# Kernel tuning notes

Hardware: AMD Instinct MI355X
Metric: run time of the kernel (lower is better)

The kernel has to match this reference:

```python
"""Two layers of a hybrid decoder trunk with parallel head groups (Hymba-style).

Each layer: adaLN-modulated pre-RMSNorm -> ONE combined input projection whose
columns are partitioned among three token mixers that all read the same
normalised input:
  A) chunked gMLP spatial gating (4 channel groups x 64, causal 128x128 W_s per group)
  B) mLSTM matrix memory (4 heads x 96, chunkwise-parallel with running-max stabiliser)
  C) stick-breaking attention (6 heads x 64, QK-norm, strictly causal, 128-query blocks)
Every branch is multiplied by its own SiLU gate path, branch outputs are
concatenated over head groups, passed through ONE output projection and added to
the residual stream through an adaLN gate.

Inputs:  x (BATCH, SEQ, D_MODEL), c (BATCH, D_MODEL), per-layer parameters stacked
         along a leading DEPTH axis.
Output:  (BATCH, SEQ, D_MODEL)
"""
import jax, jax.numpy as jnp
from jax import lax
import numpy as np

D_MODEL = 1024
BATCH = 32
SEQ = 2048
DEPTH = 2

CHUNK = 128
D_MIX = D_MODEL
GA_GROUPS = 4
GA_WIDTH = D_MIX // 4
GA_HEAD = GA_WIDTH // GA_GROUPS
MB_HEADS = 4
MB_WIDTH = 3 * D_MIX // 8
MB_HEAD = MB_WIDTH // MB_HEADS
MB_CONV = 4
SC_HEADS = 6
SC_WIDTH = D_MIX - GA_WIDTH - MB_WIDTH
SC_HEAD = SC_WIDTH // SC_HEADS
EPS = 1e-6
IN_SPLITS = (GA_WIDTH,) * 3 + (MB_WIDTH,) * 5 + (MB_HEADS,) * 2 + (SC_WIDTH,) * 4
D_IN = sum(IN_SPLITS)


def rms_norm(x, g):
    xf = x.astype(jnp.float32)
    y = xf * lax.rsqrt(jnp.mean(xf * xf, axis=-1, keepdims=True) + EPS)
    return (y * g.astype(jnp.float32)).astype(x.dtype)


def causal_conv(x, w, b):
    K, S = w.shape[0], x.shape[1]
    xp = jnp.pad(x, ((0, 0), (K - 1, 0), (0, 0)))
    y = b
    for tap in range(K):
        y = y + xp[:, tap:tap + S] * w[tap]
    return y


def spatial_gating_branch(u, v, v_norm_g, w_s, b_s):
    B, S, _ = u.shape
    nc = S // CHUNK
    u = jax.nn.gelu(u)
    v = rms_norm(jax.nn.gelu(v).reshape(B, nc, CHUNK, GA_GROUPS, GA_HEAD), v_norm_g)
    causal = jnp.tril(jnp.ones((CHUNK, CHUNK), dtype=bool))
    w = jnp.where(causal, w_s, 0).astype(v.dtype)
    sp = jnp.einsum('gts,bcsgd->bctgd', w, v) + b_s.T[:, :, None].astype(v.dtype)
    return u * sp.reshape(B, S, GA_WIDTH)


def mlstm_branch(q, k, v, i_raw, f_raw):
    out_dtype = v.dtype
    q, k, v = (a.astype(jnp.float32) for a in (q, k, v))
    B, S, H, d = q.shape
    nc = S // CHUNK
    k = k * (d ** -0.5)
    i_log = i_raw.astype(jnp.float32)
    f_log = jax.nn.log_sigmoid(f_raw.astype(jnp.float32))

    def to_chunks(a):
        a = a.reshape((B, nc, CHUNK, H) + a.shape[3:])
        return jnp.moveaxis(a, (1, 3), (0, 2))

    xs = (to_chunks(q), to_chunks(k), to_chunks(v), to_chunks(i_log), to_chunks(f_log))
    causal = jnp.tril(jnp.ones((CHUNK, CHUNK), dtype=bool))

    def step(carry, inp):
        C, n, m = carry
        qb, kb, vb, ib, lfb = inp
        bcum = jnp.cumsum(lfb, axis=-1)
        d_log = jnp.where(causal, bcum[..., :, None] - bcum[..., None, :] + ib[..., None, :], -jnp.inf)
        inter = bcum + m[..., None]
        m_t = jnp.maximum(inter, jnp.max(d_log, axis=-1))
        w_intra = jnp.exp(d_log - m_t[..., None])
        w_inter = jnp.exp(inter - m_t)
        s = jnp.einsum('bhtd,bhsd->bhts', qb, kb) * w_intra
        num = jnp.einsum('bhts,bhsd->bhtd', s, vb) + w_inter[..., None] * jnp.einsum('bhed,bhtd->bhte', C, qb)
        den = jnp.sum(s, axis=-1) + w_inter * jnp.einsum('bhd,bhtd->bht', n, qb)
        h = num / jnp.maximum(jnp.abs(den), jnp.exp(-m_t))[..., None]
        b_tot = bcum[..., -1]
        log_ws = b_tot[..., None] - bcum + ib
        m_new = jnp.maximum(b_tot + m, jnp.max(log_ws, axis=-1))
        decay = jnp.exp(b_tot + m - m_new)
        ws = jnp.exp(log_ws - m_new[..., None])
        C = decay[..., None, None] * C + jnp.einsum('bhs,bhse,bhsd->bhed', ws, vb, kb)
        n = decay[..., None] * n + jnp.einsum('bhs,bhsd->bhd', ws, kb)
        return (C, n, m_new), h

    init = (jnp.zeros((B, H, d, d), jnp.float32), jnp.zeros((B, H, d), jnp.float32),
            jnp.zeros((B, H), jnp.float32))
    _, hs = lax.scan(step, init, xs)
    h = jnp.moveaxis(hs, (0, 2), (1, 3)).reshape(B, S, H, d)
    return h.astype(out_dtype)


def stick_breaking_branch(q, k, v):
    B, S, H, d = q.shape
    scale = d ** -0.5
    outs = []
    for blk in range(S // CHUNK):
        t0 = blk * CHUNK
        kv_len = t0 + CHUNK
        qb, kb, vb = q[:, t0:kv_len], k[:, :kv_len], v[:, :kv_len]
        z = jnp.einsum('bthd,bshd->bhts', qb, kb).astype(jnp.float32) * scale
        t_idx = t0 + jnp.arange(CHUNK)
        s_idx = jnp.arange(kv_len)
        strict = s_idx[None, :] < t_idx[:, None]
        log_not = jnp.where(strict, jax.nn.log_sigmoid(-z), 0.0)
        suffix = lax.cumsum(log_not, axis=3, reverse=True) - log_not
        a = jnp.where(strict, jnp.exp(jax.nn.log_sigmoid(z) + suffix), 0.0)
        outs.append(jnp.einsum('bhts,bshd->bthd', a.astype(vb.dtype), vb))
    return jnp.concatenate(outs, axis=1)


def hybrid_layer(x, c_act, norm_g, w_ada, b_ada, w_in, ga_v_norm, ga_ws, ga_bs,
                 mb_conv_w, mb_conv_b, mb_b_i, mb_b_f, mb_h_norm, sc_q_norm, sc_k_norm, w_out):
    B, S, _ = x.shape
    shift, scale, gate = jnp.split(c_act @ w_ada + b_ada, 3, axis=-1)
    h = rms_norm(x, norm_g) * (1 + scale[:, None]) + shift[:, None]
    proj = h @ w_in
    offsets = [int(o) for o in np.cumsum(IN_SPLITS)[:-1]]
    (ga_u, ga_v, ga_z, mb_q, mb_k, mb_v, mb_o, mb_z, mb_i, mb_f,
     sc_q, sc_k, sc_v, sc_z) = jnp.split(proj, offsets, axis=-1)

    y_a = spatial_gating_branch(ga_u, ga_v, ga_v_norm, ga_ws, ga_bs) * jax.nn.silu(ga_z)

    qk = jax.nn.silu(causal_conv(jnp.concatenate([mb_q, mb_k], axis=-1), mb_conv_w, mb_conv_b))
    q_b, k_b = jnp.split(qk, 2, axis=-1)
    heads_b = lambda a: a.reshape(B, S, MB_HEADS, MB_HEAD)
    h_b = mlstm_branch(heads_b(q_b), heads_b(k_b), heads_b(mb_v), mb_i + mb_b_i, mb_f + mb_b_f)
    h_b = rms_norm(h_b, mb_h_norm).reshape(B, S, MB_WIDTH)
    y_b = jax.nn.sigmoid(mb_o) * h_b * jax.nn.silu(mb_z)

    heads_c = lambda a: a.reshape(B, S, SC_HEADS, SC_HEAD)
    h_c = stick_breaking_branch(rms_norm(heads_c(sc_q), sc_q_norm), rms_norm(heads_c(sc_k), sc_k_norm),
                                heads_c(sc_v))
    y_c = h_c.reshape(B, S, SC_WIDTH) * jax.nn.silu(sc_z)

    y = jnp.concatenate([y_a, y_b, y_c], axis=-1) @ w_out
    return x + gate[:, None] * y


def setup_inputs(seed: int = 0) -> dict:
    key = jax.random.key(seed)
    ks = jax.random.split(key, 17)
    nrm = lambda k, shape: jax.random.normal(k, shape, jnp.float32)
    D = D_MODEL
    return {
        "x": nrm(ks[0], (BATCH, SEQ, D)),
        "c": nrm(ks[1], (BATCH, D)),
        "norm_g": 1.0 + 0.02 * nrm(ks[2], (DEPTH, D)),
        "w_ada": nrm(ks[3], (DEPTH, D, 3 * D)) * (0.5 * D ** -0.5),
        "b_ada": 0.01 * nrm(ks[4], (DEPTH, 3 * D)),
        "w_in": nrm(ks[5], (DEPTH, D, D_IN)) * D ** -0.5,
        "ga_v_norm": 1.0 + 0.02 * nrm(ks[6], (DEPTH, GA_GROUPS, GA_HEAD)),
        "ga_ws": nrm(ks[7], (DEPTH, GA_GROUPS, CHUNK, CHUNK)) * CHUNK ** -0.5,
        "ga_bs": 1.0 + 0.02 * nrm(ks[8], (DEPTH, GA_GROUPS, CHUNK)),
        "mb_conv_w": nrm(ks[9], (DEPTH, MB_CONV, 2 * MB_WIDTH)) * MB_CONV ** -0.5,
        "mb_conv_b": 0.01 * nrm(ks[10], (DEPTH, 2 * MB_WIDTH)),
        "mb_b_i": 0.1 * nrm(ks[11], (DEPTH, MB_HEADS)),
        "mb_b_f": jnp.linspace(3.0, 6.0, MB_HEADS, dtype=jnp.float32)[None, :] + 0.01 * nrm(ks[12], (DEPTH, MB_HEADS)),
        "mb_h_norm": 1.0 + 0.02 * nrm(ks[13], (DEPTH, MB_HEADS, MB_HEAD)),
        "sc_q_norm": 1.0 + 0.02 * nrm(ks[14], (DEPTH, SC_HEAD)),
        "sc_k_norm": 1.0 + 0.02 * nrm(ks[15], (DEPTH, SC_HEAD)),
        "w_out": nrm(ks[16], (DEPTH, D_MIX, D)) * D_MIX ** -0.5,
    }


def reference(x, c, norm_g, w_ada, b_ada, w_in, ga_v_norm, ga_ws, ga_bs, mb_conv_w, mb_conv_b,
              mb_b_i, mb_b_f, mb_h_norm, sc_q_norm, sc_k_norm, w_out):
    c_act = jax.nn.silu(c)
    for l in range(DEPTH):
        x = hybrid_layer(x, c_act, norm_g[l], w_ada[l], b_ada[l], w_in[l], ga_v_norm[l], ga_ws[l],
                         ga_bs[l], mb_conv_w[l], mb_conv_b[l], mb_b_i[l], mb_b_f[l], mb_h_norm[l],
                         sc_q_norm[l], sc_k_norm[l], w_out[l])
    return x
```

## Files before the change

### kernel.hip

```cpp
#include <hip/hip_runtime.h>
#include <hip/hip_cooperative_groups.h>
#include <cstdio>
#include <cstdint>
namespace cg = cooperative_groups;
#ifndef ONE_LAUNCH
#define ONE_LAUNCH 1
#endif
namespace pg8 {
#define PG8_LAS __attribute__((address_space(3)))
typedef unsigned short bf16_t;
typedef short bf16x8 __attribute__((ext_vector_type(8)));
typedef float f32x4 __attribute__((ext_vector_type(4)));
typedef unsigned u32x4 __attribute__((ext_vector_type(4)));
constexpr int BM = 256, BK = 64, HALF = 128, HTB = HALF * BK * 2  , STAGE_BYTES = 8 * HTB, NXCD = 8, WGM = 8;

__host__ __device__ __forceinline__ int lds_byte(int r, int c) { const int st = (r >> 4) * 2 + (c >> 5), rr = r & 15, cc = c & 31, ob = rr * 64 + cc * 2; return st * 1024 + (ob ^ (((ob >> 9) & 1) << 5)); }
__host__ __device__ __forceinline__ void stage_rc(int b, int& R, int& C) { const int st = b / 1024, sb = b % 1024, swz = sb ^ (((sb >> 9) & 1) << 5); R = (st >> 1) * 16 + swz / 64; C = (st & 1) * 32 + (swz % 64) / 2; }
__host__ __device__ __forceinline__ int perm32(int rho) { const int n = rho >> 4, i = rho & 15; return 8 * (i >> 2) + 4 * n + (i & 3); }

struct Unit { int pm, pn; };
struct Gemm { const bf16_t* A; const bf16_t* Bt; int M, N, K; };

struct StaticOrder {
    int nM, nN, nwg, G, c;
// ... 315 lines not shown
        for (int k = 0; k < 128; k += 4) {
            const float w0 = wp[(size_t)k * 3072], w1 = wp[(size_t)(k + 1) * 3072], w2 = wp[(size_t)(k + 2) * 3072], w3 = wp[(size_t)(k + 3) * 3072];
#pragma unroll
            for (int b = 0; b < 32; ++b) { const f32x4 cv = *(const LAS f32x4*)(cs + b * 1024 + kbase + k); acc[b] += cv[0] * w0 + cv[1] * w1 + cv[2] * w2 + cv[3] * w3; }
        }
        __syncthreads();
        LAS float* part = (LAS float*)lds;
#pragma unroll
        for (int b = 0; b < 32; ++b) part[(wid * 32 + b) * 64 + lane] = acc[b];
        __syncthreads();
        {
            const int nn = tid & 63, bg = tid >> 6;
#pragma unroll
            for (int bb = 0; bb < 4; ++bb) { const int b = bg * 4 + bb; float s = 0.f;
#pragma unroll
                for (int w = 0; w < 8; ++w) s += part[(w * 32 + b) * 64 + nn];
                mod[((size_t)l * 32 + b) * 3072 + nb * 64 + nn] = s + b_ada[l * 3072 + nb * 64 + nn]; }
        }
    }
    __syncthreads();
    LAS float* scr = (LAS float*)(lds + wid * 16384);
    int gw = blockIdx.x * 8 + wid, NGW = gridDim.x * 8;
    if (gridDim.x >= 192) { if (blockIdx.x < 96) return; gw -= 96 * 8; NGW -= 96 * 8; }
    constexpr int I_IN = 16 * (NPJ / 32), I_OUT = 16 * (DM / 32);
    for (int it = gw; it < 2 * (I_IN + I_OUT); it += NGW) {
        int r = it;
        if (r < 2 * I_IN) { const int l = r / I_IN; r -= l * I_IN; p0_transpose_item<true>(w_in + (size_t)l * DM * DIN, DIN, win_t + (size_t)l * WIN_ELEMS, scr, r, NPJ / 32, lane); }
        else { r -= 2 * I_IN; const int l = r / I_OUT; r -= l * I_OUT; p0_transpose_item<false>(w_out + (size_t)l * WOUT_ELEMS, DM, wout_t + (size_t)l * WOUT_ELEMS, scr, r, DM / 32, lane); }
    }
}

__device__ __forceinline__ void p1_phase(const float* xin, const float* g, const float* modl, bf16* H, int wid, int lane) {
    const int gw = blockIdx.x * 8 + wid, NGW = gridDim.x * 8;
    for (int base = gw * 32; base < MTOK; base += NGW * 32) {
        const int b = base >> 11;
        f32x4 gs[4], sh[4];
#pragma unroll
        for (int j = 0; j < 4; ++j) { const int k = 4 * lane + 256 * j;
            const f32x4 gg = *(const f32x4*)(g + k), sc = *(const f32x4*)(modl + (size_t)b * 3072 + 1024 + k);
            gs[j] = gg * (sc + 1.0f); sh[j] = *(const f32x4*)(modl + (size_t)b * 3072 + k); }
        for (int r = 0; r < 32; ++r) {
            const float* xr = xin + (size_t)(base + r) * DM + 4 * lane;
            f32x4 v[4]; float s = 0.f;
#pragma unroll
            for (int j = 0; j < 4; ++j) { v[j] = *(const f32x4*)(xr + 256 * j); s += (v[j][0] * v[j][0] + v[j][1] * v[j][1]) + (v[j][2] * v[j][2] + v[j][3] * v[j][3]); }
            const float rs = __builtin_amdgcn_rsqf(wave_sum(s) * (1.0f / DM) + EPSN);
            bf16* orow = H + (size_t)(base + r) * DM + 4 * lane;
#pragma unroll
            for (int j = 0; j < 4; ++j) { const f32x4 o = v[j] * rs * gs[j] + sh[j]; v2u w; w.x = pk2(o[0], o[1]); w.y = pk2(o[2], o[3]); *(v2u*)(orow + 256 * j) = w; }
        }
    }
}

__device__ __forceinline__ void attn_unit(LAS unsigned char* lds, const bf16* P, bf16* Y, const float* gq, const float* gk, int b, int h, int qb, int tid, int wid, int lane) {
    LAS bf16* Ks = (LAS bf16*)lds;
    LAS bf16* Vt = (LAS bf16*)(lds + 18432);
    volatile LAS int* flags = (volatile LAS int*)(lds + 35840);
    const int tq = lane & 15, quad = lane >> 4;
    const size_t row0 = (size_t)b * SEQ;
    const int t0 = qb * 128, t = t0 + 16 * wid + tq;
    const int sr = tid >> 3, dc = tid & 7, srv = tid & 127, dcv = tid >> 7;
    const bf16* kbase = P + (row0 + sr) * NPJ + PSK + h * 64 + 8 * dc;
    const bf16* vbase = P + (row0 + srv) * NPJ + PSV + h * 64 + 8 * dcv;
    v4u kwn[2], vwn[2];
    {
        const size_t adv = (size_t)(128 * qb) * NPJ;
        kwn[0] = *(const v4u*)(kbase + adv); kwn[1] = *(const v4u*)(kbase + adv + (size_t)64 * NPJ);
        vwn[0] = *(const v4u*)(vbase + adv); vwn[1] = *(const v4u*)(vbase + adv + 32);
    }
    bf16x8 Bq0, Bq1;
    {
        const bf16* qp = P + (row0 + t) * NPJ + PSQ + h * 64;
        const v4u q0 = *(const v4u*)(qp + 8 * quad), q1 = *(const v4u*)(qp + 32 + 8 * quad);
        float qf[16];
#pragma unroll
        for (int i = 0; i < 4; ++i) { qf[2 * i] = blo(q0[i]); qf[2 * i + 1] = bhi(q0[i]); qf[8 + 2 * i] = blo(q1[i]); qf[9 + 2 * i] = bhi(q1[i]); }
        float ss = 0.f;
#pragma unroll
        for (int i = 0; i < 16; ++i) ss += qf[i] * qf[i];
        ss += __shfl_xor(ss, 16); ss += __shfl_xor(ss, 32);
        const float rs = __builtin_amdgcn_rsqf(ss * (1.0f / 64.0f) + EPSN) * (0.125f * LOG2E);
        const f32x4 g0 = *(const f32x4*)(gq + 8 * quad), g1 = *(const f32x4*)(gq + 8 * quad + 4), g2 = *(const f32x4*)(gq + 32 + 8 * quad), g3 = *(const f32x4*)(gq + 36 + 8 * quad);
#pragma unroll
        for (int i = 0; i < 4; ++i) { qf[i] *= rs * g0[i]; qf[4 + i] *= rs * g1[i]; qf[8 + i] *= rs * g2[i]; qf[12 + i] *= rs * g3[i]; }
        Bq0 = mk8(pk2(qf[0], qf[1]), pk2(qf[2], qf[3]), pk2(qf[4], qf[5]), pk2(qf[6], qf[7]));
        Bq1 = mk8(pk2(qf[8], qf[9]), pk2(qf[10], qf[11]), pk2(qf[12], qf[13]), pk2(qf[14], qf[15]));
    }
    v2u zwp[4];
    {
        const bf16* zp = P + (row0 + t) * NPJ + PSZ + h * 64 + 4 * quad;
#pragma unroll
        for (int dt = 0; dt < 4; ++dt) zwp[dt] = *(const v2u*)(zp + 16 * dt);
    }
    f32x4 O[4];
#pragma unroll
    for (int i = 0; i < 4; ++i) O[i] = (f32x4){0.f, 0.f, 0.f, 0.f};
    float R = 1.0f;
    bool wdone = false;
    if (tid < 3) flags[tid] = 0;
    const int tg = 8 * qb + wid;
    const f32x4 gk0 = *(const f32x4*)(gk + 8 * dc), gk1 = *(const f32x4*)(gk + 8 * dc + 4);
    int it = 0;
    for (int kt = qb; kt >= 0; --kt, ++it) {
        {
            v4u kw[2], vw[2];
            kw[0] = kwn[0]; kw[1] = kwn[1]; vw[0] = vwn[0]; vw[1] = vwn[1];
            if (kt > 0) {
                const size_t adv = (size_t)(128 * (kt - 1)) * NPJ;
                kwn[0] = *(const v4u*)(kbase + adv); kwn[1] = *(const v4u*)(kbase + adv + (size_t)64 * NPJ);
                vwn[0] = *(const v4u*)(vbase + adv); vwn[1] = *(const v4u*)(vbase + adv + 32);
            }
#pragma unroll
            for (int hf = 0; hf < 2; ++hf) {
                float kf[8];
#pragma unroll
                for (int i = 0; i < 4; ++i) { kf[2 * i] = blo(kw[hf][i]); kf[2 * i + 1] = bhi(kw[hf][i]); }
                float ss = 0.f;
#pragma unroll
                for (int i = 0; i < 8; ++i) ss += kf[i] * kf[i];
                ss += __shfl_xor(ss, 1); ss += __shfl_xor(ss, 2); ss += __shfl_xor(ss, 4);
                const float rs = __builtin_amdgcn_rsqf(ss * (1.0f / 64.0f) + EPSN);
#pragma unroll
                for (int i = 0; i < 4; ++i) { kf[i] *= rs * gk0[i]; kf[4 + i] *= rs * gk1[i]; }
                v4u o; o.x = pk2(kf[0], kf[1]); o.y = pk2(kf[2], kf[3]); o.z = pk2(kf[4], kf[5]); o.w = pk2(kf[6], kf[7]);
                *(LAS v4u*)(Ks + (sr + 64 * hf) * 72 + 8 * dc) = o;
#pragma unroll
                for (int i = 0; i < 4; ++i) { Vt[(8 * (dcv + 4 * hf) + 2 * i) * 136 + srv] = (bf16)(vw[hf][i] & 0xffffu); Vt[(8 * (dcv + 4 * hf) + 2 * i + 1) * 136 + srv] = (bf16)(vw[hf][i] >> 16); }
            }
        }
        if (tid == 0) flags[(it + 1) % 3] = 0;
        LBAR();
        if (!wdone) {
#pragma unroll
            for (int p = 3; p >= 0; --p) {
                if (8 * kt + 2 * p <= tg && !wdone) {
                    float av[2][4];
#pragma unroll
                    for (int u = 1; u >= 0; --u) {
                        const int st = 2 * p + u, sg = 8 * kt + st;
                        if (sg > tg) {
#pragma unroll
                            for (int j = 0; j < 4; ++j) av[u][j] = 0.f;
                        } else {
                            const bf16x8 a0 = *(const LAS bf16x8*)(Ks + (16 * st + tq) * 72 + 8 * quad), a1 = *(const LAS bf16x8*)(Ks + (16 * st + tq) * 72 + 32 + 8 * quad);
                            f32x4 z = (f32x4){0.f, 0.f, 0.f, 0.f};
                            z = mfma16(a0, Bq0, z); z = mfma16(a1, Bq1, z);
                            float r[4], be[4];
#pragma unroll
                            for (int j = 0; j < 4; ++j) { const float e = fexp2(fminf(z[j], 80.f)); const float rr = frcp(1.0f + e); r[j] = rr; be[j] = e * rr; }
                            if (sg == tg) {
                                int tql = tq; asm volatile("" : "+v"(tql));
#pragma unroll
                                for (int j = 0; j < 4; ++j) if (4 * quad + j >= tql) { r[j] = 1.0f; be[j] = 0.f; }
                            }
                            const float x2 = r[3], x1 = x2 * r[2], x0 = x1 * r[1], T = x0 * r[0];
                            const float A_ = __shfl_xor(T, 16), Bp = T * A_, Cc = __shfl_xor(Bp, 32);
                            const float Xq = quad == 3 ? 1.0f : (quad == 2 ? A_ : (quad == 1 ? Cc : A_ * Cc));
                            const float Yv = Xq * R;
                            av[u][3] = be[3] * Yv; av[u][2] = be[2] * (x2 * Yv); av[u][1] = be[1] * (x1 * Yv); av[u][0] = be[0] * (x0 * Yv);
                            R *= Bp * Cc;
                        }
                    }
                    const bf16x8 Bf = mk8(pk2(av[0][0], av[0][1]), pk2(av[0][2], av[0][3]), pk2(av[1][0], av[1][1]), pk2(av[1][2], av[1][3]));
#pragma unroll
                    for (int dt = 0; dt < 4; ++dt) {
                        const v2u lo = *(const LAS v2u*)(Vt + (16 * dt + tq) * 136 + 32 * p + 4 * quad), hi = *(const LAS v2u*)(Vt + (16 * dt + tq) * 136 + 32 * p + 16 + 4 * quad);
                        O[dt] = mfma16(mk8(lo.x, lo.y, hi.x, hi.y), Bf, O[dt]);
                    }
                    if (__ballot(R >= 1e-20f) == 0ull) wdone = true;
                }
            }
            if (!wdone && lane == 0) flags[it % 3] = 1;
        }
        LBAR();
        if (flags[it % 3] == 0) break;
    }
    {
        bf16* yp = Y + (row0 + t) * DM + 640 + h * 64 + 4 * quad;
#pragma unroll
        for (int dt = 0; dt < 4; ++dt) {
            const v2u zw = zwp[dt];
            v2u w; w.x = pk2(O[dt][0] * siluf_(blo(zw.x)), O[dt][1] * siluf_(bhi(zw.x))); w.y = pk2(O[dt][2] * siluf_(blo(zw.y)), O[dt][3] * siluf_(bhi(zw.y)));
            *(v2u*)(yp + 16 * dt) = w;
        }
    }
}

__device__ __forceinline__ void gmlp_unit(LAS unsigned char* lds, const bf16* P, bf16* Y, const float* wsl, const float* bsl, const float* gvl, int b, int cq, int g, int tid, int wid, int lane) {
    LAS bf16* Ws = (LAS bf16*)lds;
    const int tq = lane & 15, quad = lane >> 4;
    {
        int tt = tid >> 2; asm volatile("" : "+v"(tt)); const int sc = (tid & 3) * 32;
        const float* src = wsl + ((size_t)(g * 128 + tt)) * 128 + sc;
#pragma unroll
        for (int q2 = 0; q2 < 4; ++q2) {
            f32x4 f0 = *(const f32x4*)(src + 8 * q2), f1 = *(const f32x4*)(src + 8 * q2 + 4);
#pragma unroll
            for (int i = 0; i < 4; ++i) { if (sc + 8 * q2 + i > tt) f0[i] = 0.f; if (sc + 8 * q2 + 4 + i > tt) f1[i] = 0.f; }
            v4u o; o.x = pk2(f0[0], f0[1]); o.y = pk2(f0[2], f0[3]); o.z = pk2(f1[0], f1[1]); o.w = pk2(f1[2], f1[3]);
            *(LAS v4u*)(Ws + tt * 136 + sc + 8 * q2) = o;
        }
    }
    const int s = tid >> 2, dq = (tid & 3) * 16, tt = 16 * wid + tq;
    const size_t tokb = (size_t)b * SEQ + 512 * cq;
    const bf16* vp = P + (tokb + s) * NPJ + PV + g * 64 + dq;
    const bf16* up = P + (tokb + tt) * NPJ + PU + g * 64 + 4 * quad;
    bf16* yp = Y + (tokb + tt) * DM + g * 64 + 4 * quad;
    const float bs = bsl[g * 128 + tt];
    v4u nv0 = *(const v4u*)vp, nv1 = *(const v4u*)(vp + 8);
    v2u nuw[4], nzw[4];
#pragma unroll
    for (int dt = 0; dt < 4; ++dt) { nuw[dt] = *(const v2u*)(up + 16 * dt); nzw[dt] = *(const v2u*)(up + (PZ - PU) + 16 * dt); }
#pragma unroll 1
    for (int c4 = 0; c4 < 4; ++c4) {
        LAS bf16* Vn = (LAS bf16*)(lds + 34816 + (c4 & 1) * 17408);
        const v4u v0 = nv0, v1 = nv1;
        v2u uw[4], zw[4];
#pragma unroll
        for (int dt = 0; dt < 4; ++dt) { uw[dt] = nuw[dt]; zw[dt] = nzw[dt]; }
        if (c4 < 3) {
            const size_t adv = (size_t)(128 * (c4 + 1)) * NPJ;
            nv0 = *(const v4u*)(vp + adv); nv1 = *(const v4u*)(vp + adv + 8);
#pragma unroll
            for (int dt = 0; dt < 4; ++dt) { nuw[dt] = *(const v2u*)(up + adv + 16 * dt); nzw[dt] = *(const v2u*)(up + adv + (PZ - PU) + 16 * dt); }
        }
        {
            float vf[16];
#pragma unroll
            for (int i = 0; i < 4; ++i) { vf[2 * i] = geluf_(blo(v0[i])); vf[2 * i + 1] = geluf_(bhi(v0[i])); vf[8 + 2 * i] = geluf_(blo(v1[i])); vf[9 + 2 * i] = geluf_(bhi(v1[i])); }
            float ss = 0.f;
#pragma unroll
            for (int i = 0; i < 16; ++i) ss += vf[i] * vf[i];
            ss += __shfl_xor(ss, 1); ss += __shfl_xor(ss, 2);
            const float rs = __builtin_amdgcn_rsqf(ss * (1.0f / 64.0f) + EPSN);
#pragma unroll
            for (int i = 0; i < 16; ++i) { const float o = vf[i] * rs * gvl[g * 64 + dq + i]; Vn[(dq + i) * 136 + s] = (bf16)(pk2(o, 0.f) & 0xffffu); }
        }
        LBAR();
        f32x4 acc[4];
#pragma unroll
        for (int i = 0; i < 4; ++i) acc[i] = (f32x4){0.f, 0.f, 0.f, 0.f};
#pragma unroll
        for (int kk = 0; kk < 4; ++kk) {
            if (kk <= (wid >> 1)) {
                const bf16x8 Bw = *(const LAS bf16x8*)(Ws + tt * 136 + 32 * kk + 8 * quad);
#pragma unroll
                for (int dt = 0; dt < 4; ++dt) { const bf16x8 Av = *(const LAS bf16x8*)(Vn + (16 * dt + tq) * 136 + 32 * kk + 8 * quad); acc[dt] = mfma16(Av, Bw, acc[dt]); }
            }
        }
        bf16* ypc = yp + (size_t)(128 * c4) * DM;
#pragma unroll
        for (int dt = 0; dt < 4; ++dt) {
            const float y0 = geluf_(blo(uw[dt].x)) * (acc[dt][0] + bs) * siluf_(blo(zw[dt].x)), y1 = geluf_(bhi(uw[dt].x)) * (acc[dt][1] + bs) * siluf_(bhi(zw[dt].x));
            const float y2 = geluf_(blo(uw[dt].y)) * (acc[dt][2] + bs) * siluf_(blo(zw[dt].y)), y3 = geluf_(bhi(uw[dt].y)) * (acc[dt][3] + bs) * siluf_(bhi(zw[dt].y));
            v2u w; w.x = pk2(y0, y1); w.y = pk2(y2, y3);
            *(v2u*)(ypc + 16 * dt) = w;
        }
    }
}

constexpr int ML_QS = 0, ML_KS = 26624, ML_KTS = 53248, ML_VTS = 79360, ML_CB = 109824, ML_GA = 133120, ML_GSTRIDE = 2688, ML_CW = 138496;
#define ML_ISSUE_LOADS(cc, TT)                                                                                                           \
    do {                                                                                                                                    \
        _Pragma("unroll") for (int itx = 0; itx < 3; ++itx) { const int idx = (TT) + 512 * itx, tk = idx / 12, dcx = idx - 12 * tk;         \
            const bf16* xp = P + (row0 + 128 * (cc) + tk) * NPJ + PMQ + h * 96 + 8 * dcx;                                                   \
            rq[itx] = *(const v4u*)xp; rk[itx] = *(const v4u*)(xp + (PMK - PMQ)); }                                                         \
        _Pragma("unroll") for (int itx = 0; itx < 3; ++itx) { const int idx = (TT) + 512 * itx, tk = idx & 127, dcx = idx >> 7;             \
            vv[itx] = *(const v4u*)(P + (row0 + 128 * (cc) + tk) * NPJ + PMV + h * 96 + 8 * dcx); }                                         \
        if ((TT) < 144) {                                                                                                                   \
            const int fi = (TT) / 24, rem = (TT) - 24 * fi, qk = rem / 12, dcx = rem - 12 * qk, jj = fi % 3, lr = (fi >= 3 ? 64 : 0) + jj;  \
            const int pp = 128 * (cc) + lr;                                                                                                 \
            const size_t colp = (size_t)(qk ? PMK : PMQ) + h * 96 + 8 * dcx;                                                                \
            const bf16* hb = HB + ((size_t)((row0 + pp) / 64) - 1) * 3 * 768 + qk * 384 + h * 96 + 8 * dcx;                                 \
            _Pragma("unroll") for (int d = 0; d < 4; ++d) {                                                                                 \
                v4u val = (v4u){0u, 0u, 0u, 0u};                                                                                            \
                if (pp - d >= 0) { if (d <= jj) val = *(const v4u*)(P + (row0 + pp - d) * NPJ + colp); else val = *(const v4u*)(hb + (size_t)(3 + jj - d) * 768); } \
                fx[3 - d] = val;                                                                                                            \
            }                                                                                                                               \
        }                                                                                                                                   \
    } while (0)
#define ML_GATES(cc, LN)                                                                                                                   \
    do {                                                                                                                                    \
        LAS float* GBw = (LAS float*)(lds + ML_GA + ((cc) & 1) * ML_GSTRIDE);                                                               \
        const int s0 = 2 * (LN);                                                                                                            \
        const float i0 = gi0 + bih, f0 = gf0 + bfh, i1 = gi1 + bih, f1 = gf1 + bfh;                                                         \
        if ((cc) < 15) { const float* gp = gate + (row0 + 128 * ((cc) + 1) + s0) * 8; gi0 = gp[h]; gf0 = gp[4 + h]; gi1 = gp[8 + h]; gf1 = gp[12 + h]; } \
        const float lf0 = logsigf_(f0), lf1 = logsigf_(f1);                                                                                 \
        const float p = lf0 + lf1; float inc = p;                                                                                           \
        _Pragma("unroll") for (int off = 1; off < 64; off <<= 1) { const float v = __shfl_up(inc, off); if ((LN) >= off) inc += v; }        \
        const float bc0 = (inc - p) + lf0, bc1 = inc;                                                                                       \
        const float a0 = i0 - bc0, a1 = i1 - bc1;                                                                                           \
        float incm = fmaxf(a0, a1);                                                                                                         \
        _Pragma("unroll") for (int off = 1; off < 64; off <<= 1) { const float v = __shfl_up(incm, off); if ((LN) >= off) incm = fmaxf(incm, v); } \
        float excm = __shfl_up(incm, 1); if ((LN) == 0) excm = -INFINITY;                                                                   \
        const float M0 = fmaxf(m_prev, fmaxf(excm, a0)), M1 = fmaxf(m_prev, incm);                                                          \
        const float M127 = __shfl(M1, 63), btot = __shfl(bc1, 63);                                                                          \
        GBw[s0] = a0 * LOG2E; GBw[s0 + 1] = a1 * LOG2E; GBw[128 + s0] = M0 * LOG2E; GBw[129 + s0] = M1 * LOG2E;                             \
        GBw[256 + s0] = fexp(m_prev - M0); GBw[257 + s0] = fexp(m_prev - M1);                                                               \
        GBw[384 + s0] = fexp(-(bc0 + M0)); GBw[385 + s0] = fexp(-(bc1 + M1));                                                               \
        GBw[512 + s0] = fexp(a0 - M127); GBw[513 + s0] = fexp(a1 - M127);                                                                   \
        if ((LN) == 0) GBw[640] = fexp(m_prev - M127);                                                                                      \
        m_prev = btot + M127;                                                                                                               \
    } while (0)
__device__ __forceinline__ void mlstm_unit(LAS unsigned char* lds, const bf16* P, const bf16* HB, const float* gate, bf16* Y, const float* convw, const float* convb, const float* bi, const float* bfv, const float* hn,
                                           int b, int h, int tid, int wid, int lane, const int mode = 0) {
    LAS bf16* QS = (LAS bf16*)(lds + ML_QS);
    LAS bf16* KS = (LAS bf16*)(lds + ML_KS);
    LAS bf16* KTS = (LAS bf16*)(lds + ML_KTS);
    LAS bf16* VTS = (LAS bf16*)(lds + ML_VTS);
    LAS bf16* CB = (LAS bf16*)(lds + ML_CB);
    const int tq = lane & 15, quad = lane >> 4;
    const size_t row0 = (size_t)b * SEQ;
    for (int i = tid; i < 112 * 104 / 2; i += 512) ((LAS unsigned*)CB)[i] = 0u;
    for (int i = tid; i < 16 * 136; i += 512) VTS[96 * 136 + i] = (i < 136) ? (bf16)0x3F80 : (bf16)0;
    LAS float* CW = (LAS float*)(lds + ML_CW);
    for (int i = tid; i < 960; i += 512) { const int qk = i / 480, r = i - 480 * qk, tap = r / 96, ch = r - 96 * tap; CW[i] = tap < 4 ? convw[tap * 768 + qk * 384 + h * 96 + ch] : convb[qk * 384 + h * 96 + ch]; }
    f32x4 Cm[6];
#pragma unroll
    for (int i = 0; i < 6; ++i) Cm[i] = (f32x4){0.f, 0.f, 0.f, 0.f};
    float m_prev = 0.f;
    const float bih = bi[h], bfh = bfv[h];
    __syncthreads();
    float gi0 = 0.f, gf0 = 0.f, gi1 = 0.f, gf1 = 0.f;
    if (wid == 0) { const float* gp = gate + (row0 + 2 * lane) * 8; gi0 = gp[h]; gf0 = gp[4 + h]; gi1 = gp[8 + h]; gf1 = gp[12 + h]; }
    if (wid == 0 && !(mode & 16)) ML_GATES(0, lane);
    v4u rq[3], rk[3], fx[4]; v4u vv[3];
#pragma unroll
    for (int d = 0; d < 4; ++d) fx[d] = (v4u){0u, 0u, 0u, 0u};
    ML_ISSUE_LOADS(0, tid);
    for (int c = 0; c < 16; ++c) {
        const size_t tok0 = row0 + 128 * c;
        int tidc = tid, lanec = lane; asm volatile("" : "+v"(tidc), "+v"(lanec));
        const int tq = lanec & 15, quad = lanec >> 4;
        LAS float* GA = (LAS float*)(lds + ML_GA + (c & 1) * ML_GSTRIDE); LAS float* GM = GA + 128; LAS float* GWI = GA + 256; LAS float* GFL = GA + 384; LAS float* GWS = GA + 512; LAS float* GSC = GA + 640;
#pragma unroll
        for (int itx = 0; itx < 3; ++itx) { const int idx = tidc + 512 * itx, tk = idx / 12, dcx = idx - 12 * tk;
            if ((tk & 63) >= 3) { *(LAS v4u*)(QS + tk * 104 + 8 * dcx) = rq[itx]; *(LAS v4u*)(KS + tk * 104 + 8 * dcx) = rk[itx]; } }
        if (tidc < 144) {
            const int fi = tidc / 24, rem = tidc - 24 * fi, qk = rem / 12, dcx = rem - 12 * qk, lr = (fi >= 3 ? 64 : 0) + fi % 3;
            const LAS float* cwp = CW + qk * 480 + 8 * dcx;
            const f32x4 cb0 = *(const LAS f32x4*)(cwp + 384), cb1 = *(const LAS f32x4*)(cwp + 388);
            f32x4 a0 = cb0, a1 = cb1;
#pragma unroll
            for (int tap = 0; tap < 4; ++tap) {
                const f32x4 w0 = *(const LAS f32x4*)(cwp + tap * 96), w1 = *(const LAS f32x4*)(cwp + tap * 96 + 4);
                const v4u xw = fx[tap];
                a0[0] = __builtin_fmaf(w0[0], blo(xw.x), a0[0]); a0[1] = __builtin_fmaf(w0[1], bhi(xw.x), a0[1]); a0[2] = __builtin_fmaf(w0[2], blo(xw.y), a0[2]); a0[3] = __builtin_fmaf(w0[3], bhi(xw.y), a0[3]);
                a1[0] = __builtin_fmaf(w1[0], blo(xw.z), a1[0]); a1[1] = __builtin_fmaf(w1[1], bhi(xw.z), a1[1]); a1[2] = __builtin_fmaf(w1[2], blo(xw.w), a1[2]); a1[3] = __builtin_fmaf(w1[3], bhi(xw.w), a1[3]);
            }
            const float sc = qk ? 0.10206207261596575f : 1.0f;
            v4u o;
            o.x = pk2(siluf_(a0[0]) * sc, siluf_(a0[1]) * sc); o.y = pk2(siluf_(a0[2]) * sc, siluf_(a0[3]) * sc);
            o.z = pk2(siluf_(a1[0]) * sc, siluf_(a1[1]) * sc); o.w = pk2(siluf_(a1[2]) * sc, siluf_(a1[3]) * sc);
            *(LAS v4u*)((qk ? KS : QS) + lr * 104 + 8 * dcx) = o;
        }
#pragma unroll
        for (int itx = 0; itx < 3; ++itx) {
            if (mode & 2) { if (vv[itx][0] == 0x12345678u) VTS[tidc] = 1; continue; }
            const int idx = tidc + 512 * itx, tk = idx & 127, dcx = idx >> 7;
#pragma unroll
            for (int i = 0; i < 4; ++i) { VTS[(8 * dcx + 2 * i) * 136 + tk] = (bf16)(vv[itx][i] & 0xffffu); VTS[(8 * dcx + 2 * i + 1) * 136 + tk] = (bf16)(vv[itx][i] >> 16); }
        }
        LBAR();
        v2u owp[6], zwp[6];
        {
            const bf16* op = P + (tok0 + 16 * wid + tq) * NPJ + PMO + h * 96 + 4 * quad;
#pragma unroll
            for (int et = 0; et < 6; ++et) { owp[et] = *(const v2u*)(op + 16 * et); zwp[et] = *(const v2u*)(op + (PMZ - PMO) + 16 * et); }
// ... 13 lines not shown
            bf16x8 Bq[3];
#pragma unroll
            for (int kk = 0; kk < 3; ++kk) Bq[kk] = *(const LAS bf16x8*)(QS + tt * 104 + 32 * kk + 8 * quad);
            f32x4 acc[7];
            const float wi = GWI[tt];
#pragma unroll
            for (int et = 0; et < 7; ++et) {
                f32x4 a = (f32x4){0.f, 0.f, 0.f, 0.f};
#pragma unroll
                for (int kk = 0; kk < 3; ++kk) a = mfma16(*(const LAS bf16x8*)(CB + (16 * et + tq) * 104 + 32 * kk + 8 * quad), Bq[kk], a);
                acc[et] = a * wi;
            }
            const float Mt2 = GM[tt];
            int ttl = tt; asm volatile("" : "+v"(ttl));
#pragma unroll
            for (int p = 0; p < 4; ++p) {
                if (2 * p <= wid) {
                    float sv[2][4];
#pragma unroll
                    for (int u = 0; u < 2; ++u) {
                        const int st = 2 * p + u;
                        if (st > wid) {
#pragma unroll
                            for (int j = 0; j < 4; ++j) sv[u][j] = 0.f;
                        } else {
                            f32x4 z = (f32x4){0.f, 0.f, 0.f, 0.f};
#pragma unroll
                            for (int kk = 0; kk < 3; ++kk) z = mfma16(*(const LAS bf16x8*)(KS + (16 * st + tq) * 104 + 32 * kk + 8 * quad), Bq[kk], z);
                            const f32x4 a4 = *(const LAS f32x4*)(GA + 16 * st + 4 * quad);
#pragma unroll
                            for (int j = 0; j < 4; ++j) { float val = z[j] * fexp2(a4[j] - Mt2); if (16 * st + 4 * quad + j > ttl) val = 0.f; sv[u][j] = val; }
                        }
                    }
                    const bf16x8 Bf = mk8(pk2(sv[0][0], sv[0][1]), pk2(sv[0][2], sv[0][3]), pk2(sv[1][0], sv[1][1]), pk2(sv[1][2], sv[1][3]));
#pragma unroll
                    for (int et = 0; et < 7; ++et) {
                        const v2u lo = *(const LAS v2u*)(VTS + (16 * et + tq) * 136 + 32 * p + 4 * quad), hi = *(const LAS v2u*)(VTS + (16 * et + tq) * 136 + 32 * p + 16 + 4 * quad);
                        acc[et] = mfma16(mk8(lo.x, lo.y, hi.x, hi.y), Bf, acc[et]);
                    }
                }
            }
            const float den = __shfl(acc[6][0], tq);
            const float inv = 1.0f / fmaxf(fabsf(den), GFL[tt]);
            float ss = 0.f;
#pragma unroll
            for (int et = 0; et < 6; ++et) { acc[et] = acc[et] * inv; ss += (acc[et][0] * acc[et][0] + acc[et][1] * acc[et][1]) + (acc[et][2] * acc[et][2] + acc[et][3] * acc[et][3]); }
            ss += __shfl_xor(ss, 16); ss += __shfl_xor(ss, 32);
            const float rs = __builtin_amdgcn_rsqf(ss * (1.0f / 96.0f) + EPSN);
            const size_t row = tok0 + tt;
            bf16* yp = Y + row * DM + 256 + h * 96 + 4 * quad;
#pragma unroll
            for (int et = 0; et < 6; ++et) {
                const v2u ow = owp[et], zw = zwp[et];
                const f32x4 hv = *(const f32x4*)(hn + h * 96 + 16 * et + 4 * quad);
                const float y0 = acc[et][0] * rs * hv[0] * blo(ow.x) * blo(zw.x), y1 = acc[et][1] * rs * hv[1] * bhi(ow.x) * bhi(zw.x);
                const float y2 = acc[et][2] * rs * hv[2] * blo(ow.y) * blo(zw.y), y3 = acc[et][3] * rs * hv[3] * bhi(ow.y) * bhi(zw.y);
                v2u w; w.x = pk2(y0, y1); w.y = pk2(y2, y3);
                *(v2u*)(yp + 16 * et) = w;
            }
        }
        if (wid == 0 && c < 15 && !(mode & 16)) ML_GATES(c + 1, lanec);
        LBAR();
        if (!(mode & 8)) {
            const float decay = GSC[0];
#pragma unroll
            for (int i = 0; i < 6; ++i) {
                const int idx = wid + 8 * i;
                if (idx < 42) {
                    const int et = idx / 6, dtl = idx - 6 * et;
                    f32x4 tmp = (f32x4){0.f, 0.f, 0.f, 0.f};
#pragma unroll
                    for (int kk = 0; kk < 4; ++kk)
                        tmp = mfma16(*(const LAS bf16x8*)(VTS + (16 * et + tq) * 136 + 32 * kk + 8 * quad), *(const LAS bf16x8*)(KTS + (16 * dtl + tq) * 136 + 32 * kk + 8 * quad), tmp);
                    Cm[i] = Cm[i] * decay + tmp;
#pragma unroll
                    for (int j = 0; j < 4; ++j) CB[(16 * et + 4 * quad + j) * 104 + 16 * dtl + tq] = (bf16)(pk2(Cm[i][j], 0.f) & 0xffffu);
                }
            }
        }
        LBAR();
    }
}

struct LayerP {
    const float *gv, *gws, *gbs, *convw, *convb, *bi, *bfv, *hn, *gq, *gk; const bf16* halo;
};
__device__ __forceinline__ int p3_fetch_(volatile LAS int* s_unit, unsigned* counter, int tid, int& pre) {
    __syncthreads();
    if (tid == 0) s_unit[0] = pre;
    __syncthreads();
    const int u = __builtin_amdgcn_readfirstlane(s_unit[0]);
    if (tid == 0) pre = (int)atomicAdd(counter, 1u);
    return u;
}
__device__ __forceinline__ void p3_phase(LAS unsigned char* lds, const bf16* P, const float* gate, bf16* Y, const LayerP& lp, unsigned* counter, int tid, int wid, int lane, const int ubase = 0, const int uend = N_UNITS, const int mode = 0) {
    volatile LAS int* s_unit = (volatile LAS int*)(lds + LDS_BYTES - 64);
#define p3_fetch(a_, b_, c_) (ubase + p3_fetch_(a_, b_, c_, pre))
    int pre = 0; if (tid == 0) pre = (int)atomicAdd(counter, 1u);
    int u = p3_fetch(s_unit, counter, tid);
#ifndef SKIP_ML
    while (u < N_ML && u < uend) { mlstm_unit(lds, P, lp.halo, gate, Y, lp.convw, lp.convb, lp.bi, lp.bfv, lp.hn, u >> 2, u & 3, tid, wid, lane, mode); u = p3_fetch(s_unit, counter, tid); }
#endif
#ifndef SKIP_AT
    while (u < N_ML + N_AT && u < uend) { const int idx = u - N_ML, qb = 15 - idx / 192, rem = idx % 192; attn_unit(lds, P, Y, lp.gq, lp.gk, rem / 6, rem % 6, qb, tid, wid, lane); u = p3_fetch(s_unit, counter, tid); }
#endif
#ifndef SKIP_GM
    while (u < uend) { const int idx = u - N_ML - N_AT; gmlp_unit(lds, P, Y, lp.gws, lp.gbs, lp.gv, idx >> 4, (idx >> 2) & 3, idx & 3, tid, wid, lane); u = p3_fetch(s_unit, counter, tid); }
#endif
#undef p3_fetch
}

__device__ __forceinline__ void fast_grid_barrier(unsigned* base, int seam, int tid) {
    asm volatile("s_waitcnt vmcnt(0)" ::: "memory");
    __syncthreads();
    if (tid == 0) {
        unsigned* cnt = base + seam * 128;
        unsigned* flg = cnt + 64;
        __builtin_amdgcn_fence(__ATOMIC_RELEASE, "agent");
        asm volatile("s_waitcnt vmcnt(0)" ::: "memory");
        const unsigned old = __hip_atomic_fetch_add(cnt, 1u, __ATOMIC_RELAXED, __HIP_MEMORY_SCOPE_AGENT);
        if (old == gridDim.x - 1) __hip_atomic_store(flg, 1u, __ATOMIC_RELAXED, __HIP_MEMORY_SCOPE_AGENT);
        else { unsigned sp = 0; while (__hip_atomic_load(flg, __ATOMIC_RELAXED, __HIP_MEMORY_SCOPE_AGENT) == 0u) { __builtin_amdgcn_s_sleep(2); if (++sp > (1u << 22)) break; } }
        __builtin_amdgcn_fence(__ATOMIC_ACQUIRE, "agent");
        asm volatile("s_waitcnt vmcnt(0)" ::: "memory");
    }
    __syncthreads();
}

#ifndef P3_WID
#define P3_WID wid
#endif
#ifndef DUP_MODE
#define DUP_MODE 0
#endif
struct Args { const float* in[17]; float* out; unsigned char* ws; int ph_lo, ph_hi; };
struct RowOrder {
    int c;
    __device__ __forceinline__ bool next(int i, pg8::Unit& u) const { if (i >= DM / 256) return false; u.pm = c; u.pn = i; return true; }
    __device__ __forceinline__ void a_ready(const pg8::Unit&) const {}
    __device__ __forceinline__ void done(const pg8::Unit&) const {}
};
typedef const __attribute__((address_space(4))) Args* KArgP;
template <int PH>
__device__ __forceinline__ void run_phase(LAS unsigned char* lds, int tid, int wid, int lane) {
#if defined(__HIP_DEVICE_COMPILE__)
    KArgP ap = (KArgP)__builtin_amdgcn_kernarg_segment_ptr(); asm volatile("" : "+s"(ap));
    const Args a = *ap;
#else
    const Args a{};
#endif
    unsigned char* ws = a.ws;
    float* mod = (float*)(ws + WS_MOD); float* gate = (float*)(ws + WS_GATE);
    bf16* win_t = (bf16*)(ws + WS_WIN); bf16* wout_t = (bf16*)(ws + WS_WOUT);
    bf16* H = (bf16*)(ws + WS_H); bf16* PJ = (bf16*)(ws + WS_PROJ);
    if constexpr (PH == 0) {
#ifndef SKIP_P0
        p0_phase(lds, a.in[1], a.in[3], a.in[4], a.in[5], a.in[16], mod, win_t, wout_t, tid, wid, lane);
#endif
    } else {
        constexpr int l = (PH - 1) >> 2, sub = (PH - 1) & 3;
        const float* xin = l == 0 ? a.in[0] : a.out;
        if constexpr (sub == 0) {
#ifndef SKIP_P1
            p1_phase(xin, a.in[2] + l * DM, mod + (size_t)l * 32 * 3072, H, wid, lane);
#endif
        } else if constexpr (sub == 1) {
#ifndef SKIP_G1
            pg8::Gemm g{H, win_t + (size_t)l * WIN_ELEMS, MTOK, NPJ, DM}; pg8::StaticOrder S; S.init(MTOK, NPJ, (int)gridDim.x, (int)blockIdx.x);
            EpiProj E{PJ, gate, a.in[9] + l * 4 * 768, a.in[10] + l * 768, (bf16*)(ws + WS_HALO)};
            pg8::gemm_phase<EpiProj, pg8::StaticOrder, true, true>(lds, g, S, E);
#if defined(DUP_P2)
            if (l == 0) { __syncthreads(); pg8::gemm_phase<EpiProj, pg8::StaticOrder, true, true>(lds, g, S, E); }
#endif
#endif
        } else if constexpr (sub == 2) {
            LayerP lp;
            lp.gv = a.in[6] + l * 256; lp.gws = a.in[7] + (size_t)l * 4 * 128 * 128; lp.gbs = a.in[8] + l * 512; lp.convw = a.in[9] + l * 4 * 768; lp.convb = a.in[10] + l * 768;
            lp.bi = a.in[11] + l * 4; lp.bfv = a.in[12] + l * 4; lp.hn = a.in[13] + l * 384; lp.gq = a.in[14] + l * 64; lp.gk = a.in[15] + l * 64; lp.halo = (const bf16*)(ws + WS_HALO);
            p3_phase(lds, PJ, gate, H, lp, (unsigned*)(ws + WS_CTL) + 64 * l, tid, P3_WID, lane);
#if defined(DUP_P3)
            if (l == 0) { __syncthreads(); p3_phase(lds, PJ, gate, (bf16*)(ws + 800 * MiB), lp, (unsigned*)(ws + WS_CTL) + 64 * (l + 2), tid, P3_WID, lane, DUP_LO, DUP_HI, DUP_MODE); }
#endif
        } else {
#ifndef SKIP_G2
            pg8::Gemm g{H, wout_t + (size_t)l * WOUT_ELEMS, MTOK, DM, DM};
            EpiOut E{xin, a.out, mod + (size_t)l * 32 * 3072 + 2048};
            if (false && l == 0 && gridDim.x == MTOK / 256) {
                RowOrder S{(int)blockIdx.x};
                pg8::gemm_phase<EpiOut, RowOrder, true, true>(lds, g, S, E);
                asm volatile("s_waitcnt vmcnt(0)" ::: "memory");
                __syncthreads();
                __builtin_amdgcn_fence(__ATOMIC_ACQUIRE, "agent");
                p1_phase(a.out, a.in[2] + DM, mod + (size_t)32 * 3072, H, wid, lane);
            } else {
                pg8::StaticOrder S; S.init(MTOK, DM, (int)gridDim.x, (int)blockIdx.x);
                pg8::gemm_phase<EpiOut, pg8::StaticOrder, true, true>(lds, g, S, E);
            }
#endif
        }
    }
}
__global__ void __launch_bounds__(512, 2) hybrid_fwd(Args a) {
    extern __shared__ __attribute__((aligned(16))) unsigned char lds_raw[];
    LAS unsigned char* lds = (LAS unsigned char*)lds_raw;
    const int tid = threadIdx.x, lane = tid & 63, wid = __builtin_amdgcn_readfirstlane(tid >> 6);
    const int lo = a.ph_lo, hi = a.ph_hi;
#define IN(k) (lo <= (k) && (k) < hi)
#ifdef DUP_SYNC
#define EXTRA_SYNC() do { cg::this_grid().sync(); cg::this_grid().sync(); } while (0)
#else
#define EXTRA_SYNC() do { } while (0)
#endif
#define SEAM(k) fast_grid_barrier((unsigned*)(a.ws + 1024), (k), tid)
#define PHASE(k) do { if (IN(k)) { run_phase<k>(lds, tid, wid, lane); if (IN((k) + 1)) { SEAM(k); EXTRA_SYNC(); } } } while (0)
    if (hi > NPHASE) cg::this_grid().sync();
    const bool fused45 = false && (gridDim.x == MTOK / 256) && IN(4) && IN(5);
    PHASE(0); PHASE(1); PHASE(2); PHASE(3);
    if (fused45) { run_phase<4>(lds, tid, wid, lane); if (IN(6)) SEAM(5); }
    else { PHASE(4); PHASE(5); }
    PHASE(6); PHASE(7); PHASE(8);
#undef PHASE
#undef IN
}

extern "C" void kernel_launch(void* const* d_in, const int* in_sizes, int n_in, void* d_out, int out_size, void* d_ws, size_t ws_size, hipStream_t stream) {
    static int grid = 0;
    if (grid == 0) {
        if (n_in != 17 || out_size != MTOK * DM || ws_size < WS_END) { fprintf(stderr, "kernel_launch: unexpected shapes (n_in %d out %d ws %zu)\n", n_in, out_size, ws_size); grid = -1; return; }
        int dev = 0, cus = 0, per_cu = 0;
        (void)hipGetDevice(&dev);
        (void)hipDeviceGetAttribute(&cus, hipDeviceAttributeMultiprocessorCount, dev);
        if (hipFuncSetAttribute((const void*)hybrid_fwd, hipFuncAttributeMaxDynamicSharedMemorySize, LDS_BYTES) != hipSuccess) { fprintf(stderr, "kernel_launch: hipFuncSetAttribute failed\n"); }
        if (hipOccupancyMaxActiveBlocksPerMultiprocessor(&per_cu, (const void*)hybrid_fwd, 512, LDS_BYTES) != hipSuccess || per_cu < 1) { fprintf(stderr, "kernel_launch: occupancy query gave %d\n", per_cu); per_cu = 1; }
        (void)hipGetLastError();
        if (cus <= 0) cus = 256;
        grid = cus * 1;
        (void)per_cu;
    }
    if (grid < 0) return;
    (void)hipMemsetAsync((char*)d_ws + WS_CTL, 0, 8192, stream);
    Args a{};
    for (int i = 0; i < 17; ++i) a.in[i] = (const float*)d_in[i];
    a.out = (float*)d_out; a.ws = (unsigned char*)d_ws;
#if ONE_LAUNCH
    a.ph_lo = 0; a.ph_hi = NPHASE;
    void* args[] = {&a};
    hipError_t e = hipLaunchCooperativeKernel((const void*)hybrid_fwd, dim3(grid), dim3(512), args, LDS_BYTES, stream);
    if (e != hipSuccess) fprintf(stderr, "cooperative launch failed: %s (grid %d)\n", hipGetErrorString(e), grid);
#else
    for (int ph = 0; ph < NPHASE; ++ph) {
        a.ph_lo = ph; a.ph_hi = ph + 1;
        hipLaunchKernelGGL(hybrid_fwd, dim3(grid), dim3(512), LDS_BYTES, stream, a);
    }
#endif
}
```

Measured before the change: 2.380 ms.

## Prefetch next attention unit, cache norm weights in LDS/registers, enable fused out-proj+norm

Several changes in one step. The dynamic work queue now looks two units ahead, so attention units can prefetch the next unit's K, V and Q tiles during their first iteration. The fetch barriers now use LBAR. gMLP norm weights move into registers and the mLSTM head-norm weights into LDS. The previously disabled fused path is switched on: the layer-0 output GEMM uses a row order with the next layer's RMSNorm fused in, which removes a grid seam when grid equals MTOK/256. The trade-off is extra register pressure and a dependency on the grid size.

```diff
diff --git a/kernel.hip b/kernel.hip
--- a/kernel.hip
+++ b/kernel.hip
@@ -391,7 +391,9 @@
     }
 }
 
-__device__ __forceinline__ void attn_unit(LAS unsigned char* lds, const bf16* P, bf16* Y, const float* gq, const float* gk, int b, int h, int qb, int tid, int wid, int lane) {
+struct AtPre { v4u k[2], v[2], q[2]; };
+__device__ __forceinline__ void attn_unit(LAS unsigned char* lds, const bf16* P, bf16* Y, const float* gq, const float* gk, int b, int h, int qb, int tid, int wid, int lane,
+                                          const bool have, AtPre& pf, const bool nvalid, const int nb, const int nh, const int nqb) {
     LAS bf16* Ks = (LAS bf16*)lds;
     LAS bf16* Vt = (LAS bf16*)(lds + 18432);
     volatile LAS int* flags = (volatile LAS int*)(lds + 35840);
@@ -401,16 +403,17 @@
     const int sr = tid >> 3, dc = tid & 7, srv = tid & 127, dcv = tid >> 7;
     const bf16* kbase = P + (row0 + sr) * NPJ + PSK + h * 64 + 8 * dc;
     const bf16* vbase = P + (row0 + srv) * NPJ + PSV + h * 64 + 8 * dcv;
-    v4u kwn[2], vwn[2];
-    {
+    v4u kwn[2], vwn[2], q0, q1;
+    if (have) { kwn[0] = pf.k[0]; kwn[1] = pf.k[1]; vwn[0] = pf.v[0]; vwn[1] = pf.v[1]; q0 = pf.q[0]; q1 = pf.q[1]; }
+    else {
         const size_t adv = (size_t)(128 * qb) * NPJ;
         kwn[0] = *(const v4u*)(kbase + adv); kwn[1] = *(const v4u*)(kbase + adv + (size_t)64 * NPJ);
         vwn[0] = *(const v4u*)(vbase + adv); vwn[1] = *(const v4u*)(vbase + adv + 32);
+        const bf16* qp = P + (row0 + t) * NPJ + PSQ + h * 64;
+        q0 = *(const v4u*)(qp + 8 * quad); q1 = *(const v4u*)(qp + 32 + 8 * quad);
     }
     bf16x8 Bq0, Bq1;
     {
-        const bf16* qp = P + (row0 + t) * NPJ + PSQ + h * 64;
-        const v4u q0 = *(const v4u*)(qp + 8 * quad), q1 = *(const v4u*)(qp + 32 + 8 * quad);
         float qf[16];
 #pragma unroll
         for (int i = 0; i < 4; ++i) { qf[2 * i] = blo(q0[i]); qf[2 * i + 1] = bhi(q0[i]); qf[8 + 2 * i] = blo(q1[i]); qf[9 + 2 * i] = bhi(q1[i]); }
@@ -511,6 +514,15 @@
             }
             if (!wdone && lane == 0) flags[it % 3] = 1;
         }
+        if (it == 0 && nvalid) {
+            const size_t nrow0 = (size_t)nb * SEQ, nadv = (size_t)(128 * nqb) * NPJ;
+            const bf16* nk = P + (nrow0 + sr) * NPJ + PSK + nh * 64 + 8 * dc + nadv;
+            const bf16* nv = P + (nrow0 + srv) * NPJ + PSV + nh * 64 + 8 * dcv + nadv;
+            pf.k[0] = *(const v4u*)nk; pf.k[1] = *(const v4u*)(nk + (size_t)64 * NPJ);
+            pf.v[0] = *(const v4u*)nv; pf.v[1] = *(const v4u*)(nv + 32);
+            const bf16* nq = P + (nrow0 + 128 * nqb + 16 * wid + tq) * NPJ + PSQ + nh * 64;
+            pf.q[0] = *(const v4u*)(nq + 8 * quad); pf.q[1] = *(const v4u*)(nq + 32 + 8 * quad);
+        }
         LBAR();
         if (flags[it % 3] == 0) break;
     }
@@ -546,6 +558,9 @@
     const bf16* up = P + (tokb + tt) * NPJ + PU + g * 64 + 4 * quad;
     bf16* yp = Y + (tokb + tt) * DM + g * 64 + 4 * quad;
     const float bs = bsl[g * 128 + tt];
+    float gvr[16];
+#pragma unroll
+    for (int i = 0; i < 4; ++i) { const f32x4 t4 = *(const f32x4*)(gvl + g * 64 + dq + 4 * i); gvr[4 * i] = t4[0]; gvr[4 * i + 1] = t4[1]; gvr[4 * i + 2] = t4[2]; gvr[4 * i + 3] = t4[3]; }
     v4u nv0 = *(const v4u*)vp, nv1 = *(const v4u*)(vp + 8);
     v2u nuw[4], nzw[4];
 #pragma unroll
@@ -573,7 +588,7 @@
             ss += __shfl_xor(ss, 1); ss += __shfl_xor(ss, 2);
             const float rs = __builtin_amdgcn_rsqf(ss * (1.0f / 64.0f) + EPSN);
 #pragma unroll
-            for (int i = 0; i < 16; ++i) { const float o = vf[i] * rs * gvl[g * 64 + dq + i]; Vn[(dq + i) * 136 + s] = (bf16)(pk2(o, 0.f) & 0xffffu); }
+            for (int i = 0; i < 16; ++i) { const float o = vf[i] * rs * gvr[i]; Vn[(dq + i) * 136 + s] = (bf16)(pk2(o, 0.f) & 0xffffu); }
         }
         LBAR();
         f32x4 acc[4];
@@ -653,6 +668,8 @@
     for (int i = tid; i < 112 * 104 / 2; i += 512) ((LAS unsigned*)CB)[i] = 0u;
     for (int i = tid; i < 16 * 136; i += 512) VTS[96 * 136 + i] = (i < 136) ? (bf16)0x3F80 : (bf16)0;
     LAS float* CW = (LAS float*)(lds + ML_CW);
+    LAS float* HNL = (LAS float*)(lds + ML_CW + 3840);
+    if (tid < 96) HNL[tid] = hn[h * 96 + tid];
     for (int i = tid; i < 960; i += 512) { const int qk = i / 480, r = i - 480 * qk, tap = r / 96, ch = r - 96 * tap; CW[i] = tap < 4 ? convw[tap * 768 + qk * 384 + h * 96 + ch] : convb[qk * 384 + h * 96 + ch]; }
     f32x4 Cm[6];
 #pragma unroll
@@ -772,7 +789,7 @@
 #pragma unroll
             for (int et = 0; et < 6; ++et) {
                 const v2u ow = owp[et], zw = zwp[et];
-                const f32x4 hv = *(const f32x4*)(hn + h * 96 + 16 * et + 4 * quad);
+                const f32x4 hv = *(const LAS f32x4*)(HNL + 16 * et + 4 * quad);
                 const float y0 = acc[et][0] * rs * hv[0] * blo(ow.x) * blo(zw.x), y1 = acc[et][1] * rs * hv[1] * bhi(ow.x) * bhi(zw.x);
                 const float y2 = acc[et][2] * rs * hv[2] * blo(ow.y) * blo(zw.y), y3 = acc[et][3] * rs * hv[3] * bhi(ow.y) * bhi(zw.y);
                 v2u w; w.x = pk2(y0, y1); w.y = pk2(y2, y3);
@@ -805,24 +822,36 @@
 struct LayerP {
     const float *gv, *gws, *gbs, *convw, *convb, *bi, *bfv, *hn, *gq, *gk; const bf16* halo;
 };
-__device__ __forceinline__ int p3_fetch_(volatile LAS int* s_unit, unsigned* counter, int tid, int& pre) {
-    __syncthreads();
-    if (tid == 0) s_unit[0] = pre;
-    __syncthreads();
+__device__ __forceinline__ int p3_fetch_(volatile LAS int* s_unit, unsigned* counter, int tid, int& pre, int& pre2, int& nxt) {
+    LBAR();
+    if (tid == 0) { s_unit[0] = pre; s_unit[1] = pre2; }
+    LBAR();
     const int u = __builtin_amdgcn_readfirstlane(s_unit[0]);
-    if (tid == 0) pre = (int)atomicAdd(counter, 1u);
+    nxt = __builtin_amdgcn_readfirstlane(s_unit[1]);
+    if (tid == 0) { pre = pre2; pre2 = (int)atomicAdd(counter, 1u); }
     return u;
 }
 __device__ __forceinline__ void p3_phase(LAS unsigned char* lds, const bf16* P, const float* gate, bf16* Y, const LayerP& lp, unsigned* counter, int tid, int wid, int lane, const int ubase = 0, const int uend = N_UNITS, const int mode = 0) {
     volatile LAS int* s_unit = (volatile LAS int*)(lds + LDS_BYTES - 64);
-#define p3_fetch(a_, b_, c_) (ubase + p3_fetch_(a_, b_, c_, pre))
-    int pre = 0; if (tid == 0) pre = (int)atomicAdd(counter, 1u);
+#define p3_fetch(a_, b_, c_) (ubase + p3_fetch_(a_, b_, c_, pre, pre2, nxt_))
+    int pre = 0, pre2 = 0, nxt_ = 0; if (tid == 0) { pre = (int)atomicAdd(counter, 1u); pre2 = (int)atomicAdd(counter, 1u); }
     int u = p3_fetch(s_unit, counter, tid);
 #ifndef SKIP_ML
     while (u < N_ML && u < uend) { mlstm_unit(lds, P, lp.halo, gate, Y, lp.convw, lp.convb, lp.bi, lp.bfv, lp.hn, u >> 2, u & 3, tid, wid, lane, mode); u = p3_fetch(s_unit, counter, tid); }
 #endif
 #ifndef SKIP_AT
-    while (u < N_ML + N_AT && u < uend) { const int idx = u - N_ML, qb = 15 - idx / 192, rem = idx % 192; attn_unit(lds, P, Y, lp.gq, lp.gk, rem / 6, rem % 6, qb, tid, wid, lane); u = p3_fetch(s_unit, counter, tid); }
+    {
+        AtPre pf; bool have = false;
+#pragma unroll
+        for (int i = 0; i < 2; ++i) { pf.k[i] = (v4u){0u, 0u, 0u, 0u}; pf.v[i] = (v4u){0u, 0u, 0u, 0u}; pf.q[i] = (v4u){0u, 0u, 0u, 0u}; }
+        while (u < N_ML + N_AT && u < uend) {
+            const int idx = u - N_ML, qb = 15 - idx / 192, rem = idx % 192;
+            const int nu = ubase + nxt_; const bool nvalid = nu < N_ML + N_AT && nu < uend; const int nidx = nu - N_ML, nqb = 15 - nidx / 192, nrem = nidx % 192;
+            attn_unit(lds, P, Y, lp.gq, lp.gk, rem / 6, rem % 6, qb, tid, wid, lane, have, pf, nvalid, nrem / 6, nrem % 6, nqb);
+            have = nvalid;
+            u = p3_fetch(s_unit, counter, tid);
+        }
+    }
 #endif
 #ifndef SKIP_GM
     while (u < uend) { const int idx = u - N_ML - N_AT; gmlp_unit(lds, P, Y, lp.gws, lp.gbs, lp.gv, idx >> 4, (idx >> 2) & 3, idx & 3, tid, wid, lane); u = p3_fetch(s_unit, counter, tid); }
@@ -905,7 +934,7 @@
 #ifndef SKIP_G2
             pg8::Gemm g{H, wout_t + (size_t)l * WOUT_ELEMS, MTOK, DM, DM};
             EpiOut E{xin, a.out, mod + (size_t)l * 32 * 3072 + 2048};
-            if (false && l == 0 && gridDim.x == MTOK / 256) {
+            if (l == 0 && gridDim.x == MTOK / 256) {
                 RowOrder S{(int)blockIdx.x};
                 pg8::gemm_phase<EpiOut, RowOrder, true, true>(lds, g, S, E);
                 asm volatile("s_waitcnt vmcnt(0)" ::: "memory");
@@ -934,7 +963,7 @@
 #define SEAM(k) fast_grid_barrier((unsigned*)(a.ws + 1024), (k), tid)
 #define PHASE(k) do { if (IN(k)) { run_phase<k>(lds, tid, wid, lane); if (IN((k) + 1)) { SEAM(k); EXTRA_SYNC(); } } } while (0)
     if (hi > NPHASE) cg::this_grid().sync();
-    const bool fused45 = false && (gridDim.x == MTOK / 256) && IN(4) && IN(5);
+    const bool fused45 = (gridDim.x == MTOK / 256) && IN(4) && IN(5);
     PHASE(0); PHASE(1); PHASE(2); PHASE(3);
     if (fused45) { run_phase<4>(lds, tid, wid, lane); if (IN(6)) SEAM(5); }
     else { PHASE(4); PHASE(5); }
```

Result: no change. 2.368 ms (-0.5%).
